# Optimization experiments

Hardware: AMD Instinct MI355X
Metric: run time of the kernel (lower is better)

Reference implementation:

```python
import jax, jax.numpy as jnp
from jax import lax


D_MODEL = 1024
BATCH = 4
SEQ = 4096
DEPTH = 4
DEC_BATCH = 16
DEC_SEQ = 2048

D_ATTN = 512
N_Q_HEADS = 8
N_KV_HEADS = 2
HEAD_DIM = 64
Q_PER_KV = N_Q_HEADS // N_KV_HEADS
KV_DIM = N_KV_HEADS * HEAD_DIM
WINDOW = 128
BLOCK = 128
D_LRU = 512
N_LRU_BLOCKS = 8
LRU_BLOCK = D_LRU // N_LRU_BLOCKS
CONV_WIDTH = 4
CONV_PAD_LEFT = 2
CONV_PAD_RIGHT = CONV_WIDTH - 1 - CONV_PAD_LEFT
LRU_C = 8.0
N_DIR = 2
D_MIX = D_ATTN + D_LRU
D_IN = D_ATTN + 2 * KV_DIM + 2 * D_LRU
D_FF = ((8 * D_MODEL + 2) // 3 + 255) // 256 * 256
N_MOD = 6
EPS = 1e-6


def rmsnorm(x, g):
    xf = x.astype(jnp.float32)
    y = xf * lax.rsqrt(jnp.mean(xf * xf, axis=-1, keepdims=True) + EPS)
    return (y * g.astype(jnp.float32)).astype(x.dtype)


def alibi_slopes():
    h = jnp.arange(N_Q_HEADS, dtype=jnp.float32) + 1.0
    return jnp.exp2(-8.0 * h / N_Q_HEADS)


def banded_attention(q, k, v, sink):
    B, S = q.shape[0], q.shape[1]
    nb = S // BLOCK
    f32 = jnp.float32
    qb = q.astype(f32).reshape(B, nb, BLOCK, N_KV_HEADS, Q_PER_KV, HEAD_DIM)
    pad = ((0, 0), (BLOCK, BLOCK), (0, 0))
    kp = jnp.pad(k.astype(f32), pad).reshape(B, nb + 2, BLOCK, N_KV_HEADS, HEAD_DIM)
    vp = jnp.pad(v.astype(f32), pad).reshape(B, nb + 2, BLOCK, N_KV_HEADS, HEAD_DIM)
    kb = jnp.concatenate([kp[:, :-2], kp[:, 1:-1], kp[:, 2:]], axis=2)
    vb = jnp.concatenate([vp[:, :-2], vp[:, 1:-1], vp[:, 2:]], axis=2)
    scores = jnp.einsum('bnqkgd,bnskd->bnkgqs', qb, kb) * (HEAD_DIM ** -0.5)
    tq = jnp.arange(S).reshape(nb, BLOCK)
    ts = (jnp.arange(nb)[:, None] - 1) * BLOCK + jnp.arange(3 * BLOCK)[None, :]
    dist = jnp.abs(tq[:, :, None] - ts[:, None, :])
    valid = (dist <= WINDOW) & (ts[:, None, :] >= 0) & (ts[:, None, :] < S)
    slopes = alibi_slopes().reshape(N_KV_HEADS, Q_PER_KV)
    bias = -slopes[None, :, :, None, None] * dist[:, None, None].astype(f32)
    logits = jnp.where(valid[None, :, None, None], scores + bias[None], -1e30)
    sink_col = jnp.broadcast_to(
        sink.astype(f32).reshape(N_KV_HEADS, Q_PER_KV)[None, None, :, :, None, None],
        logits.shape[:-1] + (1,))
    p = jax.nn.softmax(jnp.concatenate([logits, sink_col], axis=-1), axis=-1)[..., :-1]
    out = jnp.einsum('bnkgqs,bnskd->bnqkgd', p, vb)
    return out.reshape(B, S, D_ATTN).astype(q.dtype)


def _lin_combine(e1, e2):
    a1, b1 = e1
    a2, b2 = e2
    return a1 * a2, a2 * b1 + b2


def rglru_bidir(x, conv_w, conv_b, w_rg, b_rg, w_ig, b_ig, lam):
    B, S = x.shape[0], x.shape[1]
    f32 = jnp.float32
    xp = jnp.pad(x, ((0, 0), (CONV_PAD_LEFT, CONV_PAD_RIGHT), (0, 0)))
    xc = conv_b
    for j in range(CONV_WIDTH):
        xc = xc + xp[:, j:j + S] * conv_w[j]
    xf = xc.astype(f32)
    xblk = xf.reshape(B, S, N_LRU_BLOCKS, LRU_BLOCK)
    r = jax.nn.sigmoid(jnp.einsum('bsnc,dncm->dbsnm', xblk, w_rg.astype(f32)).reshape(N_DIR, B, S, D_LRU)
                       + b_rg.astype(f32)[:, None, None, :])
    i = jax.nn.sigmoid(jnp.einsum('bsnc,dncm->dbsnm', xblk, w_ig.astype(f32)).reshape(N_DIR, B, S, D_LRU)
                       + b_ig.astype(f32)[:, None, None, :])
    log_a = LRU_C * r * jax.nn.log_sigmoid(lam.astype(f32))[:, None, None, :]
    a = jnp.exp(log_a)
    u = jnp.sqrt(jnp.maximum(1.0 - a * a, 0.0)) * (i * xf[None])
    _, h_fwd = lax.associative_scan(_lin_combine, (a[0], u[0]), axis=1)
    _, h_bwd = lax.associative_scan(_lin_combine, (a[1], u[1]), axis=1, reverse=True)
    return (h_fwd + h_bwd).astype(x.dtype)


def trunk(x, c, w_mod, b_mod, g_norm1, w_in, sink, conv_w, conv_b, w_rg, b_rg, w_ig, b_ig, lam,
          g_attn_out, g_lru_out, w_out, g_norm2, w_ffn_in, w_ffn_out, g_final):
    c_act = jax.nn.silu(c)
    s1 = D_ATTN
    s2 = s1 + KV_DIM
    s3 = s2 + KV_DIM
    s4 = s3 + D_LRU
    for l in range(DEPTH):
        mod = (c_act @ w_mod[l] + b_mod[l])[:, None, :]
        sh1, sc1, gt1, sh2, sc2, gt2 = jnp.split(mod, N_MOD, axis=-1)
        h = rmsnorm(x, g_norm1[l]) * (1.0 + sc1) + sh1
        z = h @ w_in[l]
        q, k, v, xr, gate = jnp.split(z, [s1, s2, s3, s4], axis=-1)
        attn = banded_attention(q, k, v, sink[l])
        lru = rglru_bidir(xr, conv_w[l], conv_b[l], w_rg[l], b_rg[l], w_ig[l], b_ig[l], lam[l])
        lru = lru * jax.nn.gelu(gate)
        mix = jnp.concatenate([rmsnorm(attn, g_attn_out[l]), rmsnorm(lru, g_lru_out[l])], axis=-1)
        x = x + gt1 * (mix @ w_out[l])
        h = rmsnorm(x, g_norm2[l]) * (1.0 + sc2) + sh2
        gu = h @ w_ffn_in[l]
        g_, u_ = jnp.split(gu, 2, axis=-1)
        x = x + gt2 * ((jax.nn.silu(g_) * u_) @ w_ffn_out[l])
    return rmsnorm(x, g_final)


def setup_inputs(seed: int = 0) -> dict:
    key = jax.random.key(seed)
    ks = jax.random.split(key, 32)
    f32 = jnp.float32
    nrm = lambda k, shape, s: jax.random.normal(k, shape, f32) * s
    u = jax.random.uniform(ks[14], (DEPTH, N_DIR, D_LRU), f32, 0.9, 0.999)
    p = u ** (1.0 / LRU_C)
    lam = jnp.log(p) - jnp.log1p(-p)
    return {
        'x_prompt': nrm(ks[0], (BATCH, SEQ, D_MODEL), 1.0),
        'x_sample': nrm(ks[1], (DEC_BATCH, DEC_SEQ, D_MODEL), 1.0),
        'c_prompt': nrm(ks[2], (BATCH, D_MODEL), 1.0),
        'c_sample': nrm(ks[3], (DEC_BATCH, D_MODEL), 1.0),
        'w_mod': nrm(ks[4], (DEPTH, D_MODEL, N_MOD * D_MODEL), 0.5 * D_MODEL ** -0.5),
        'b_mod': nrm(ks[5], (DEPTH, N_MOD * D_MODEL), 0.02),
        'g_norm1': 1.0 + nrm(ks[6], (DEPTH, D_MODEL), 0.02),
        'w_in': nrm(ks[7], (DEPTH, D_MODEL, D_IN), D_MODEL ** -0.5),
        'sink': nrm(ks[8], (DEPTH, N_Q_HEADS), 0.5),
        'conv_w': nrm(ks[9], (DEPTH, CONV_WIDTH, D_LRU), CONV_WIDTH ** -0.5),
        'conv_b': nrm(ks[10], (DEPTH, D_LRU), 0.02),
        'w_rg': nrm(ks[11], (DEPTH, N_DIR, N_LRU_BLOCKS, LRU_BLOCK, LRU_BLOCK), LRU_BLOCK ** -0.5),
        'b_rg': nrm(ks[12], (DEPTH, N_DIR, D_LRU), 0.02),
        'w_ig': nrm(ks[13], (DEPTH, N_DIR, N_LRU_BLOCKS, LRU_BLOCK, LRU_BLOCK), LRU_BLOCK ** -0.5),
        'b_ig': nrm(ks[15], (DEPTH, N_DIR, D_LRU), 0.02),
        'lam': lam,
        'g_attn_out': 1.0 + nrm(ks[16], (DEPTH, D_ATTN), 0.02),
        'g_lru_out': 1.0 + nrm(ks[17], (DEPTH, D_LRU), 0.02),
        'w_out': nrm(ks[18], (DEPTH, D_MIX, D_MODEL), D_MIX ** -0.5),
        'g_norm2': 1.0 + nrm(ks[19], (DEPTH, D_MODEL), 0.02),
        'w_ffn_in': nrm(ks[20], (DEPTH, D_MODEL, 2 * D_FF), D_MODEL ** -0.5),
        'w_ffn_out': nrm(ks[21], (DEPTH, D_FF, D_MODEL), D_FF ** -0.5),
        'g_final': 1.0 + nrm(ks[22], (D_MODEL,), 0.02),
    }


def reference(x_prompt, x_sample, c_prompt, c_sample, w_mod, b_mod, g_norm1, w_in, sink, conv_w, conv_b,
              w_rg, b_rg, w_ig, b_ig, lam, g_attn_out, g_lru_out, w_out, g_norm2, w_ffn_in, w_ffn_out, g_final):
    y_prompt = trunk(x_prompt, c_prompt, w_mod, b_mod, g_norm1, w_in, sink, conv_w, conv_b, w_rg, b_rg,
                     w_ig, b_ig, lam, g_attn_out, g_lru_out, w_out, g_norm2, w_ffn_in, w_ffn_out, g_final)
    y_sample = trunk(x_sample, c_sample, w_mod, b_mod, g_norm1, w_in, sink, conv_w, conv_b, w_rg, b_rg,
                     w_ig, b_ig, lam, g_attn_out, g_lru_out, w_out, g_norm2, w_ffn_in, w_ffn_out, g_final)
    return (y_prompt, y_sample)
```

## Files before the change

### kernel.hip

```cpp
#include <hip/hip_runtime.h>
#include <hip/hip_cooperative_groups.h>
#include <cstdio>
#include <cstdint>
namespace cg = cooperative_groups;

constexpr int MTOK = 49152, DM = 1024, DIN = 1792, DFF = 2816, NFI = 5632, NLAYER = 4, NB = 20, NMODC = 6144;
constexpr float EPS = 1e-6f, LOG2E = 1.4426950408889634f;
__device__ __forceinline__ int row_batch(int row) { return row < 16384 ? (row >> 12) : 4 + ((row - 16384) >> 11); }
__device__ __forceinline__ int batch_row0(int b) { return b < 4 ? b * 4096 : 16384 + (b - 4) * 2048; }
__device__ __forceinline__ int batch_len(int b) { return b < 4 ? 4096 : 2048; }
namespace pg8 {
#define PG8_LAS __attribute__((address_space(3)))
typedef unsigned short bf16_t;
typedef short bf16x8 __attribute__((ext_vector_type(8)));
typedef float f32x4 __attribute__((ext_vector_type(4)));
typedef unsigned u32x4 __attribute__((ext_vector_type(4)));
constexpr int BM = 256, BK = 64, HALF = 128, HTB = HALF * BK * 2  , STAGE_BYTES = 8 * HTB, NXCD = 8, WGM = 8;

__host__ __device__ __forceinline__ int lds_byte(int r, int c) { const int st = (r >> 4) * 2 + (c >> 5), rr = r & 15, cc = c & 31, ob = rr * 64 + cc * 2; return st * 1024 + (ob ^ (((ob >> 9) & 1) << 5)); }
__host__ __device__ __forceinline__ void stage_rc(int b, int& R, int& C) { const int st = b / 1024, sb = b % 1024, swz = sb ^ (((sb >> 9) & 1) << 5); R = (st >> 1) * 16 + swz / 64; C = (st & 1) * 32 + (swz % 64) / 2; }
__host__ __device__ __forceinline__ int perm32(int rho) { const int n = rho >> 4, i = rho & 15; return 8 * (i >> 2) + 4 * n + (i & 3); }

struct Unit { int pm, pn; };
struct Gemm { const bf16_t* A; const bf16_t* Bt; int M, N, K; };

struct StaticOrder {
    int nM, nN, nwg, G, c;
    __host__ __device__ void init(int M, int N, int G_, int c_) { nM = M / BM; nN = N / BM; nwg = nM * nN; G = G_; c = c_; }
    __host__ __device__ bool next(int i, Unit& u) const {
        const long L = (long)i * G + c; if (L >= nwg) return false;
        int wgid = (int)L; { const int q = nwg / NXCD, r = nwg % NXCD, xcd = wgid % NXCD, off = wgid / NXCD; wgid = (xcd < r ? xcd * (q + 1) : r * (q + 1) + (xcd - r) * q) + off; }
        const int nig = WGM * nN, gid = wgid / nig, fm = gid * WGM, gsz = (nM - fm) < WGM ? (nM - fm) : WGM;
        u.pm = fm + ((wgid % nig) % gsz); u.pn = (wgid % nig) / gsz; return true;
    }
    __device__ __forceinline__ void a_ready(const Unit&) const {}
    __device__ __forceinline__ void done(const Unit&) const {}
};

__device__ __forceinline__ unsigned cvt_pk_bf16(float lo, float hi) { unsigned r; asm("v_cvt_pk_bf16_f32 %0, %1, %2" : "=v"(r) : "v"(lo), "v"(hi)); return r; }
__device__ __forceinline__ float row_rstd(const float* rowsq, int row) {
    float s = 0.f;
#pragma unroll
    for (int p = 0; p < 16; ++p) s += rowsq[(size_t)p * MTOK + row];
    return rsqrtf(s * (1.0f / DM) + EPS);
}
struct EpiZ {
    static constexpr bool PERM = true, AFTER_DRAIN = false;
    bf16_t* O; int ldc; const float* rowsq; const float* shw;
    __device__ __forceinline__ void operator()(const f32x4 (&acc)[2][2][4][2], const Unit& u, int wr, int wc, int fr, int fq) const {
        const int row0 = u.pm * BM + wr * 64 + fr; const int b = row_batch(u.pm * BM);
        const int col0 = u.pn * BM + wc * 32 + 8 * fq;
        f32x4 bv[2][2];
#pragma unroll
        for (int bj = 0; bj < 2; ++bj)
#pragma unroll
            for (int n = 0; n < 2; ++n) bv[bj][n] = *(const f32x4*)(shw + (size_t)b * ldc + col0 + bj * HALF + 4 * n);
#pragma unroll
        for (int ai = 0; ai < 2; ++ai)
#pragma unroll
            for (int m = 0; m < 4; ++m) { const int row = row0 + ai * HALF + m * 16; const float rs = row_rstd(rowsq, row);
                bf16_t* rowp = O + (size_t)row * ldc + col0;
#pragma unroll
                for (int bj = 0; bj < 2; ++bj) { const f32x4 v0 = acc[ai][bj][m][0] * rs + bv[bj][0], v1 = acc[ai][bj][m][1] * rs + bv[bj][1];
                    u32x4 w; w.x = cvt_pk_bf16(v0[0], v0[1]); w.y = cvt_pk_bf16(v0[2], v0[3]); w.z = cvt_pk_bf16(v1[0], v1[1]); w.w = cvt_pk_bf16(v1[2], v1[3]);
                    *(u32x4*)(rowp + bj * HALF) = w; } }
    }
};
struct EpiSwiGLU {
    static constexpr bool PERM = true, AFTER_DRAIN = false;
    bf16_t* O; const float* rowsq; const float* shw;
    __device__ __forceinline__ void operator()(const f32x4 (&acc)[2][2][4][2], const Unit& u, int wr, int wc, int fr, int fq) const {
        const int row0 = u.pm * BM + wr * 64 + fr; const int b = row_batch(u.pm * BM);
        const int col0 = u.pn * BM + wc * 32 + 8 * fq, ocol = u.pn * HALF + wc * 32 + 8 * fq;
        f32x4 bv[2][2];
#pragma unroll
        for (int bj = 0; bj < 2; ++bj)
#pragma unroll
            for (int n = 0; n < 2; ++n) bv[bj][n] = *(const f32x4*)(shw + (size_t)b * NFI + col0 + bj * HALF + 4 * n);
#pragma unroll
        for (int ai = 0; ai < 2; ++ai)
#pragma unroll
            for (int m = 0; m < 4; ++m) { const int row = row0 + ai * HALF + m * 16; const float rs = row_rstd(rowsq, row);
                float o[8];
#pragma unroll
                for (int n = 0; n < 2; ++n) { const f32x4 g = acc[ai][0][m][n] * rs + bv[0][n], uu = acc[ai][1][m][n] * rs + bv[1][n];
#pragma unroll
                    for (int j = 0; j < 4; ++j) { const float s = __builtin_amdgcn_rcpf(1.0f + __builtin_amdgcn_exp2f(-LOG2E * g[j])); o[4 * n + j] = g[j] * s * uu[j]; } }
                u32x4 w; w.x = cvt_pk_bf16(o[0], o[1]); w.y = cvt_pk_bf16(o[2], o[3]); w.z = cvt_pk_bf16(o[4], o[5]); w.w = cvt_pk_bf16(o[6], o[7]);
                *(u32x4*)(O + (size_t)row * DFF + ocol) = w; }
    }
};
struct EpiRes {
    static constexpr bool PERM = true, AFTER_DRAIN = false;
    float* x; const float* gt; const float* gn; const float* sc; bf16_t* hb; float* rowsq_out;
    __device__ __forceinline__ void operator()(const f32x4 (&acc)[2][2][4][2], const Unit& u, int wr, int wc, int fr, int fq) const {
        const int row0 = u.pm * BM + wr * 64 + fr; const int b = row_batch(u.pm * BM);
        const int col0 = u.pn * BM + wc * 32 + 8 * fq;
        f32x4 gv[2][2], mv[2][2];
#pragma unroll
        for (int bj = 0; bj < 2; ++bj)
#pragma unroll
            for (int n = 0; n < 2; ++n) { const int c = col0 + bj * HALF + 4 * n; gv[bj][n] = *(const f32x4*)(gt + (size_t)b * NMODC + c);
                if (hb) { const f32x4 g4 = *(const f32x4*)(gn + c), s4 = *(const f32x4*)(sc + (size_t)b * NMODC + c); mv[bj][n] = g4 * (s4 + 1.0f); } else mv[bj][n] = (f32x4){0.f, 0.f, 0.f, 0.f}; }
#pragma unroll
        for (int ai = 0; ai < 2; ++ai)
#pragma unroll
            for (int m = 0; m < 4; ++m) { const int row = row0 + ai * HALF + m * 16; float* xp = x + (size_t)row * DM + col0; float ss = 0.f;
#pragma unroll
                for (int bj = 0; bj < 2; ++bj) { f32x4 xn[2];
#pragma unroll
                    for (int n = 0; n < 2; ++n) { const f32x4 xv = *(const f32x4*)(xp + bj * HALF + 4 * n); xn[n] = xv + gv[bj][n] * acc[ai][bj][m][n];
                        *(f32x4*)(xp + bj * HALF + 4 * n) = xn[n]; ss += (xn[n][0] * xn[n][0] + xn[n][1] * xn[n][1]) + (xn[n][2] * xn[n][2] + xn[n][3] * xn[n][3]); }
                    if (hb) { const f32x4 h0 = xn[0] * mv[bj][0], h1 = xn[1] * mv[bj][1];
                        u32x4 w; w.x = cvt_pk_bf16(h0[0], h0[1]); w.y = cvt_pk_bf16(h0[2], h0[3]); w.z = cvt_pk_bf16(h1[0], h1[1]); w.w = cvt_pk_bf16(h1[2], h1[3]);
                        *(u32x4*)(hb + (size_t)row * DM + col0 + bj * HALF) = w; } }
                ss += __shfl_xor(ss, 16); ss += __shfl_xor(ss, 32);
                if (fq == 0) rowsq_out[(size_t)(u.pn * 4 + wc) * MTOK + row] = ss; }
    }
};

template <class Epi, class Sched, bool ALIGN_EPI = false, bool SP2 = false>
__device__ __forceinline__ void gemm_phase(PG8_LAS unsigned char* lds, const Gemm g, const Sched& S, const Epi& E) {
    int tid_ = threadIdx.x; asm volatile("" : "+v"(tid_)); const int tid = tid_, wid = __builtin_amdgcn_readfirstlane(tid >> 6), lane = tid & 63, wr = wid >> 2, wc = wid & 3, fr = lane & 15, fq = lane >> 4;
    const int K = g.K, nt = K / BK;
    unsigned voffA[2], voffB[2];
#pragma unroll
    for (int i = 0; i < 2; ++i) { int R, C; stage_rc(tid * 16 + i * 8192, R, C); const int Rb = Epi::PERM ? ((R & ~31) + perm32(R & 31)) : R;
        voffA[i] = (unsigned)(R * K + C) * 2u; voffB[i] = (unsigned)(Rb * K + C) * 2u; }
    const size_t kstep = (size_t)(BK * 2);
    const size_t hstep = (size_t)HALF * K * 2;
    const size_t tstep = 2 * hstep;
    const unsigned ldsw = (unsigned)wid * 1024u;
    const int aoff = lds_byte(wr * 64 + fr, fq * 8), boff = lds_byte(wc * 32 + fr, fq * 8);
#define PG8_SA(b, h) (((b) * 2 + (h)) * HTB)
#define PG8_SB(b, h) ((4 + (b) * 2 + (h)) * HTB)
#define PG8_STAGE(bufoff, gbase, voff) do { _Pragma("unroll") for (int _i = 0; _i < 2; ++_i) \
        __builtin_amdgcn_global_load_lds((const unsigned*)((const char*)(gbase) + (voff)[_i]), (PG8_LAS unsigned*)(lds + (bufoff) + ldsw + _i * 8192), 16, 0, 0); } while (0)
#define PG8_LDA(dst, b, h) do { _Pragma("unroll") for (int m = 0; m < 4; ++m) _Pragma("unroll") for (int k = 0; k < 2; ++k) dst[m][k] = *(const PG8_LAS bf16x8*)(lds + PG8_SA(b, h) + aoff + m * 2048 + k * 1024); } while (0)
#define PG8_LDB(dst, b, h) do { _Pragma("unroll") for (int n = 0; n < 2; ++n) _Pragma("unroll") for (int k = 0; k < 2; ++k) dst[n][k] = *(const PG8_LAS bf16x8*)(lds + PG8_SB(b, h) + boff + n * 2048 + k * 1024); } while (0)
#define PG8_MMA(ai, bj, At, Bt) do { __builtin_amdgcn_s_setprio(1); _Pragma("unroll") for (int m = 0; m < 4; ++m) _Pragma("unroll") for (int n = 0; n < 2; ++n) _Pragma("unroll") for (int k = 0; k < 2; ++k) \
        acc[ai][bj][m][n] = __builtin_amdgcn_mfma_f32_16x16x32_bf16(Bt[n][k], At[m][k], acc[ai][bj][m][n], 0, 0, 0); __builtin_amdgcn_s_setprio(0); } while (0)
#define PG8_WAIT_V(n) asm volatile("s_waitcnt vmcnt(" #n ")" ::: "memory")
#define PG8_WAIT_L(n) asm volatile("s_waitcnt lgkmcnt(" #n ")" ::: "memory")
#define PG8_BAR __builtin_amdgcn_s_barrier()
#define PG8_SCHED __builtin_amdgcn_sched_barrier(0)
    Unit cur, nxt; int ui = 0;
    if (!S.next(0, cur)) return;
    f32x4 acc[2][2][4][2];
#pragma unroll
    for (int a = 0; a < 2; ++a)
#pragma unroll
        for (int b = 0; b < 2; ++b)
#pragma unroll
            for (int m = 0; m < 4; ++m)
#pragma unroll
                for (int n = 0; n < 2; ++n) acc[a][b][m][n] = (f32x4){0.f, 0.f, 0.f, 0.f};
    bf16x8 At[4][2], B0[2][2], B1[2][2];
    const char* cA = (const char*)g.A + (size_t)cur.pm * tstep; const char* cB = (const char*)g.Bt + (size_t)cur.pn * tstep;
    S.a_ready(cur);
    if constexpr (SP2) {
        PG8_STAGE(PG8_SB(0, 0), cB, voffB); PG8_STAGE(PG8_SB(0, 1), cB + hstep, voffB); PG8_STAGE(PG8_SA(0, 0), cA, voffA); PG8_STAGE(PG8_SA(0, 1), cA + hstep, voffA);
        if (wr == 1) PG8_BAR;
        PG8_WAIT_V(2); PG8_BAR;
        PG8_STAGE(PG8_SB(1, 0), cB + kstep, voffB); PG8_STAGE(PG8_SA(1, 0), cA + kstep, voffA); PG8_STAGE(PG8_SB(1, 1), cB + hstep + kstep, voffB);
        PG8_WAIT_V(6); PG8_BAR;
    } else {
        PG8_STAGE(PG8_SB(0, 0), cB, voffB); PG8_STAGE(PG8_SA(0, 0), cA, voffA); PG8_STAGE(PG8_SB(0, 1), cB + hstep, voffB); PG8_STAGE(PG8_SA(0, 1), cA + hstep, voffA);
        if (wr == 1) PG8_BAR;
        PG8_WAIT_V(4); PG8_BAR;
        PG8_STAGE(PG8_SB(1, 0), cB + kstep, voffB); PG8_STAGE(PG8_SA(1, 0), cA + kstep, voffA); PG8_STAGE(PG8_SB(1, 1), cB + hstep + kstep, voffB);
        PG8_WAIT_V(6); PG8_BAR;
    }
    for (;;) {
        const bool has_next = S.next(ui + 1, nxt);
        const char* nA = has_next ? (const char*)g.A + (size_t)nxt.pm * tstep : cA; const char* nB = has_next ? (const char*)g.Bt + (size_t)nxt.pn * tstep : cB;
        for (int t = 0; t < nt; t += 2) {
            const bool last = (t == nt - 2);
            const char* a1 = cA + (size_t)(t + 1) * kstep;
            const char* a2 = last ? nA : cA + (size_t)(t + 2) * kstep; const char* b2 = last ? nB : cB + (size_t)(t + 2) * kstep;
            const char* a3 = a2 + kstep; const char* b3 = b2 + kstep;
            if (last && has_next) S.a_ready(nxt);
            if constexpr (SP2) {
            PG8_LDB(B0, 0, 0); PG8_LDB(B1, 0, 1); PG8_SCHED; PG8_LDA(At, 0, 0); PG8_STAGE(PG8_SA(1, 1), a1 + hstep, voffA);
            PG8_WAIT_V(8); PG8_WAIT_L(0); PG8_BAR; PG8_MMA(0, 0, At, B0); PG8_MMA(0, 1, At, B1); PG8_BAR; PG8_SCHED;
            PG8_LDA(At, 0, 1); PG8_STAGE(PG8_SB(0, 0), b2, voffB); PG8_STAGE(PG8_SB(0, 1), b2 + hstep, voffB); PG8_STAGE(PG8_SA(0, 0), a2, voffA);
            PG8_WAIT_V(8); PG8_WAIT_L(0); PG8_BAR; PG8_MMA(1, 0, At, B0); PG8_MMA(1, 1, At, B1); PG8_BAR; PG8_SCHED;
            PG8_LDB(B0, 1, 0); PG8_LDB(B1, 1, 1); PG8_SCHED; PG8_LDA(At, 1, 0); PG8_STAGE(PG8_SA(0, 1), a2 + hstep, voffA);
            PG8_WAIT_V(8); PG8_WAIT_L(0); PG8_BAR; PG8_MMA(0, 0, At, B0); PG8_MMA(0, 1, At, B1); PG8_BAR; PG8_SCHED;
            PG8_LDA(At, 1, 1); PG8_STAGE(PG8_SB(1, 0), b3, voffB); PG8_STAGE(PG8_SB(1, 1), b3 + hstep, voffB); PG8_STAGE(PG8_SA(1, 0), a3, voffA);
            PG8_WAIT_V(8); PG8_WAIT_L(0); PG8_BAR; PG8_MMA(1, 0, At, B0); PG8_MMA(1, 1, At, B1); PG8_BAR; PG8_SCHED;
            } else {
            PG8_LDB(B0, 0, 0); PG8_SCHED; PG8_LDA(At, 0, 0); PG8_STAGE(PG8_SA(1, 1), a1 + hstep, voffA);
            PG8_WAIT_L(8); PG8_BAR; PG8_WAIT_L(0); PG8_MMA(0, 0, At, B0); PG8_BAR; PG8_SCHED;
            PG8_LDB(B1, 0, 1); PG8_STAGE(PG8_SB(0, 0), b2, voffB);
            PG8_BAR; PG8_WAIT_L(0); PG8_MMA(0, 1, At, B1); PG8_BAR;
            PG8_LDA(At, 0, 1); PG8_STAGE(PG8_SA(0, 0), a2, voffA);
            PG8_BAR; PG8_WAIT_L(0); PG8_MMA(1, 0, At, B0); PG8_BAR; PG8_SCHED;
            PG8_STAGE(PG8_SB(0, 1), b2 + hstep, voffB);
            PG8_WAIT_V(6); PG8_BAR; PG8_MMA(1, 1, At, B1); PG8_BAR;
            PG8_LDB(B0, 1, 0); PG8_SCHED; PG8_LDA(At, 1, 0); PG8_STAGE(PG8_SA(0, 1), a2 + hstep, voffA);
// ... 177 lines not shown
                p0 = __builtin_amdgcn_mfma_f32_32x32x16_bf16(k0f, qf, p0, 0, 0, 0);
                p1 = __builtin_amdgcn_mfma_f32_32x32x16_bf16(k1f, qf, p1, 0, 0, 0);
            }
            int dbase = t0 + 32 * qt + r32 - kb * 64 - 4 * hi; asm volatile("" : "+v"(dbase));
            float bm = -1e30f;
#pragma unroll
            for (int r = 0; r < 16; ++r) { const int dd = dbase - ((r & 3) + 8 * (r >> 2));
                int d_0 = dd; d_0 = d_0 < 0 ? -d_0 : d_0; int d_1 = dd - 32; d_1 = d_1 < 0 ? -d_1 : d_1;
                const float v0 = d_0 <= 128 ? p0[r] * sc2 - slope2 * (float)d_0 : -1e30f, v1 = d_1 <= 128 ? p1[r] * sc2 - slope2 * (float)d_1 : -1e30f;
                p0[r] = v0; p1[r] = v1; bm = fmaxf(bm, fmaxf(v0, v1)); }
            bm = fmaxf(bm, __shfl_xor(bm, 32));
            const float mn = fmaxf(mrun[qt], bm), alpha = fexp2(mrun[qt] - mn); mrun[qt] = mn;
            float ls = 0.f;
#pragma unroll
            for (int r = 0; r < 16; ++r) { p0[r] = fexp2(p0[r] - mn); p1[r] = fexp2(p1[r] - mn); ls += p0[r] + p1[r]; }
            lrun[qt] = lrun[qt] * alpha + ls;
#pragma unroll
            for (int dh = 0; dh < 2; ++dh)
#pragma unroll
                for (int r = 0; r < 16; ++r) o[qt][dh][r] *= alpha;
            __builtin_amdgcn_sched_barrier(0);
            bf16x8 pf[4];
            pf[0] = pack8(p0[0], p0[1], p0[2], p0[3], p0[4], p0[5], p0[6], p0[7]); pf[1] = pack8(p0[8], p0[9], p0[10], p0[11], p0[12], p0[13], p0[14], p0[15]);
            pf[2] = pack8(p1[0], p1[1], p1[2], p1[3], p1[4], p1[5], p1[6], p1[7]); pf[3] = pack8(p1[8], p1[9], p1[10], p1[11], p1[12], p1[13], p1[14], p1[15]);
#pragma unroll
            for (int ks = 0; ks < 4; ++ks)
#pragma unroll
                for (int dh = 0; dh < 2; ++dh) {
                    LAS const unsigned char* vp = Vl + (kv * 64 + 32 * dh + r32) * KPITCH + (16 * ks + 4 * hi) * 2;
                    const u32x2 a = *(LAS const u32x2*)vp, c = *(LAS const u32x2*)(vp + 16);
                    const u32x4 vv = {a.x, a.y, c.x, c.y};
                    o[qt][dh] = __builtin_amdgcn_mfma_f32_32x32x16_bf16(__builtin_bit_cast(bf16x8, vv), pf[ks], o[qt][dh], 0, 0, 0);
                }
        }
    }
#undef ATT_LOAD
    LDS_WAIT();
#pragma unroll
    for (int qt = 0; qt < 2; ++qt) { const float lt = lrun[qt] + __shfl_xor(lrun[qt], 32), inv = 1.0f / lt;
#pragma unroll
        for (int dh = 0; dh < 2; ++dh)
#pragma unroll
            for (int r4 = 0; r4 < 4; ++r4) { u32x2 w; w.x = cvt_pk_bf16(o[qt][dh][4 * r4] * inv, o[qt][dh][4 * r4 + 1] * inv); w.y = cvt_pk_bf16(o[qt][dh][4 * r4 + 2] * inv, o[qt][dh][4 * r4 + 3] * inv);
                *(LAS u32x2*)(Yl + (32 * qt + r32) * YPITCH + (h * 64 + 32 * dh + 8 * r4 + 4 * hi) * 2) = w; } }
    __syncthreads();
    rms_store(Yl, g_l, mix + (size_t)row0 * DM);
    __syncthreads();
}

struct LruP { const float *conv_w, *conv_b, *b_rg, *b_ig, *lam, *g_lru; const bf16_t* wg; };
template <int DIR> __device__ __forceinline__ void scan32(const f32x16& A, const f32x16& U, float& c, float& Atot, int hi, float (&hsv)[16]) {
    float Ag[4], Hg[4], oA[4], oH[4], cin[4];
#pragma unroll
    for (int gi = 0; gi < 4; ++gi) { const float a0 = A[4 * gi], a1 = A[4 * gi + 1], a2 = A[4 * gi + 2], a3 = A[4 * gi + 3], u0 = U[4 * gi], u1 = U[4 * gi + 1], u2 = U[4 * gi + 2], u3 = U[4 * gi + 3];
        Ag[gi] = (a0 * a1) * (a2 * a3); float hh;
        if (DIR == 0) { hh = u0; hh = a1 * hh + u1; hh = a2 * hh + u2; hh = a3 * hh + u3; } else { hh = u3; hh = a2 * hh + u2; hh = a1 * hh + u1; hh = a0 * hh + u0; }
        Hg[gi] = hh; oA[gi] = __shfl_xor(Ag[gi], 32); oH[gi] = __shfl_xor(hh, 32); }
#pragma unroll
    for (int g_ = 0; g_ < 4; ++g_) { const int gi = DIR == 0 ? g_ : 3 - g_;
        const float AE = hi ? oA[gi] : Ag[gi], HE = hi ? oH[gi] : Hg[gi], AO = hi ? Ag[gi] : oA[gi], HO = hi ? Hg[gi] : oH[gi];
        float ce, co;
        if (DIR == 0) { ce = c; c = AE * c + HE; co = c; c = AO * c + HO; } else { co = c; c = AO * c + HO; ce = c; c = AE * c + HE; }
        cin[gi] = hi ? co : ce; Atot *= AE * AO; }
#pragma unroll
    for (int gi = 0; gi < 4; ++gi) { float hh = cin[gi];
#pragma unroll
        for (int j_ = 0; j_ < 4; ++j_) { const int j = DIR == 0 ? j_ : 3 - j_; hh = A[4 * gi + j] * hh + U[4 * gi + j]; hsv[4 * gi + j] += hh; } }
}
template <bool FINAL> __device__ __forceinline__ void lru_unit(int cgi, const bf16_t* __restrict__ z, bf16_t* mix, const LruP P, f32x2* agg, LAS unsigned char* lds) {
    const int tid = opaque_tid(), lane = tid & 63, r32 = lane & 31, hi = lane >> 5, w = __builtin_amdgcn_readfirstlane(tid >> 6), c0 = 64 * w;
    const int row0 = cgi * 64, b = row_batch(row0), S = batch_len(b), seq0 = batch_row0(b), t0 = row0 - seq0, ch = t0 >> 6, nch = S >> 6, chunkbase = cgi - ch;
    LAS unsigned char* XC = lds + w * 9216; LAS unsigned char* Yl = lds + 73728;
    {
        const int cc = c0 + lane; const float cb = P.conv_b[cc], w0 = P.conv_w[cc], w1 = P.conv_w[512 + cc], w2 = P.conv_w[1024 + cc], w3 = P.conv_w[1536 + cc];
        const bf16_t* zp = z + (size_t)seq0 * DIN + 768 + cc;
#define XLD(t) (((t) >= 0 && (t) < S) ? bf2f(zp[(size_t)(t) * DIN]) : 0.f)
        float a0 = XLD(t0 - 2), a1 = XLD(t0 - 1), a2 = XLD(t0);
#pragma unroll 16
        for (int t = 0; t < 64; ++t) { const float a3 = XLD(t0 + t + 1); const float xc = cb + w0 * a0 + w1 * a1 + w2 * a2 + w3 * a3;
            *(LAS unsigned short*)(XC + t * KPITCH + lane * 2) = (unsigned short)(cvt_pk_bf16(xc, 0.f) & 0xffffu); a0 = a1; a1 = a2; a2 = a3; }
#undef XLD
        LDS_WAIT();
    }
#pragma unroll 1
    for (int mt = 0; mt < 2; ++mt) {
        const int chn = c0 + 32 * mt + r32;
        float hs[2][16];
#pragma unroll
        for (int s = 0; s < 2; ++s)
#pragma unroll
            for (int r = 0; r < 16; ++r) hs[s][r] = 0.f;
#pragma unroll
        for (int dir = 0; dir < 2; ++dir) {
            __builtin_amdgcn_sched_barrier(0);
            const float brg = P.b_rg[dir * 512 + chn], big = P.b_ig[dir * 512 + chn];
            const float lamv = P.lam[dir * 512 + chn], clam = -8.0f * log1pf(expf(-lamv)) * LOG2E;
            float c = 0.f, Atot = 1.f;
            if (FINAL) {
                if (dir == 0) { for (int j = 0; j < ch; ++j) { const f32x2 ah = agg[((size_t)(chunkbase + j) * 2 + 0) * 512 + chn]; c = ah.x * c + ah.y; } }
                else { for (int j = nch - 1; j > ch; --j) { const f32x2 ah = agg[((size_t)(chunkbase + j) * 2 + 1) * 512 + chn]; c = ah.x * c + ah.y; } }
            }
            const bf16_t* wr_ = P.wg + ((size_t)((dir * 2 + 0) * 8 + w) * 64 + 32 * mt + r32) * 64 + hi * 8;
            const bf16_t* wi_ = P.wg + ((size_t)((dir * 2 + 1) * 8 + w) * 64 + 32 * mt + r32) * 64 + hi * 8;
            bf16x8 bfr[4], bfi[4];
#pragma unroll
            for (int ks = 0; ks < 4; ++ks) { bfr[ks] = *(const bf16x8*)(wr_ + ks * 16); bfi[ks] = *(const bf16x8*)(wi_ + ks * 16); }
#pragma unroll
            for (int si = 0; si < 2; ++si) { const int s = dir ? 1 - si : si;
                __builtin_amdgcn_sched_barrier(0);
                f32x16 accr, acci;
#pragma unroll
                for (int r = 0; r < 16; ++r) { accr[r] = 0.f; acci[r] = 0.f; }
#pragma unroll
                for (int ks = 0; ks < 4; ++ks) { const bf16x8 af = *(LAS const bf16x8*)(XC + (32 * s + r32) * KPITCH + (16 * ks + 8 * hi) * 2);
                    accr = __builtin_amdgcn_mfma_f32_32x32x16_bf16(af, bfr[ks], accr, 0, 0, 0); acci = __builtin_amdgcn_mfma_f32_32x32x16_bf16(af, bfi[ks], acci, 0, 0, 0); }
#pragma unroll
                for (int r = 0; r < 16; ++r) { const float xv = bf2f(*(LAS const unsigned short*)(XC + (32 * s + crow(r, hi)) * KPITCH + (32 * mt + r32) * 2));
                    const float rr = fsigmoid(accr[r] + brg), ii = fsigmoid(acci[r] + big), a = fexp2(rr * clam);
                    accr[r] = a; acci[r] = sqrtf(fmaxf(1.0f - a * a, 0.f)) * ii * xv; }
                if (dir == 0) scan32<0>(accr, acci, c, Atot, hi, hs[s]); else scan32<1>(accr, acci, c, Atot, hi, hs[s]);
            }
            if (!FINAL) { if (hi == 0) agg[((size_t)cgi * 2 + dir) * 512 + chn] = (f32x2){Atot, c}; }
        }
        if (FINAL) {
#pragma unroll
            for (int s = 0; s < 2; ++s) { __builtin_amdgcn_sched_barrier(0);
#pragma unroll
                for (int r = 0; r < 16; ++r) { const int t = 32 * s + crow(r, hi); const float gte = bf2f(z[(size_t)(row0 + t) * DIN + 1280 + chn]);
                    const float ge = gte * frcp(1.0f + fexp2(-LOG2E * 1.5957691216f * (gte + 0.044715f * gte * gte * gte)));
                    *(LAS unsigned short*)(Yl + t * YPITCH + chn * 2) = (unsigned short)(cvt_pk_bf16(hs[s][r] * ge, 0.f) & 0xffffu); } }
        }
    }
    if (FINAL) {
        __syncthreads();
        rms_store(Yl, P.g_lru, mix + (size_t)row0 * DM + 512);
        __syncthreads();
    }
}

#ifndef EN_P0
#define EN_P0 1
#endif
#ifndef EN_P1
#define EN_P1 1
#endif
#ifndef EN_G1
#define EN_G1 1
#endif
#ifndef EN_G2
#define EN_G2 1
#endif
#ifndef EN_G3
#define EN_G3 1
#endif
#ifndef EN_G4
#define EN_G4 1
#endif
#ifndef EN_ATT
#define EN_ATT 1
#endif
#ifndef EN_LRUA
#define EN_LRUA 1
#endif
#ifndef EN_LRUB
#define EN_LRUB 1
#endif
__global__ void __launch_bounds__(512, 2) fwd_megakernel(Args a) {
    extern __shared__ __attribute__((aligned(16))) unsigned char lds_raw[];
    LAS unsigned char* lds = (LAS unsigned char*)lds_raw;
    cg::grid_group grid = cg::this_grid();
    const int G = gridDim.x, bx = blockIdx.x, NGW = G * 8;
#define PHASE_IDS() const int tid = opaque_tid(), lane = tid & 63, wave = __builtin_amdgcn_readfirstlane(tid >> 6), gw = bx * 8 + wave; (void)lane; (void)gw
    unsigned char* ws = a.ws;
    bf16_t* Wt_in = (bf16_t*)(ws + WS_WIN); bf16_t* Wt_out = (bf16_t*)(ws + WS_WOUT); bf16_t* Wt_fi = (bf16_t*)(ws + WS_WFI); bf16_t* Wt_fo = (bf16_t*)(ws + WS_WFO);
    bf16_t* Wg = (bf16_t*)(ws + WS_WG); float* mod = (float*)(ws + WS_MOD); float* shw1 = (float*)(ws + WS_SHW1); float* shw2 = (float*)(ws + WS_SHW2);
    float* rsq1 = (float*)(ws + WS_RSQ1); float* rsq2 = (float*)(ws + WS_RSQ2); f32x2* agg = (f32x2*)(ws + WS_AGG);
    bf16_t* hb = (bf16_t*)(ws + WS_HB); bf16_t* zb = (bf16_t*)(ws + WS_Z); bf16_t* mix = (bf16_t*)(ws + WS_MIX); bf16_t* hid = (bf16_t*)(ws + WS_HID);
    float* xres = a.out;

    if (EN_P0) {
        PHASE_IDS();
        LAS float* vl = (LAS float*)lds; LAS float* red = (LAS float*)(lds + 81920);
        if (bx < 384) {
            for (int i = tid; i < NB * 1024; i += 512) { const int b = i >> 10, k = i & 1023; const float v = b < 4 ? a.in[2][b * 1024 + k] : a.in[3][(b - 4) * 1024 + k];
                vl[k * NB + b] = v * fsigmoid(v); }
            __syncthreads();
            for (int it = bx; it < 384; it += G) { const int l = it / 96, chk = it % 96;
                gemv20_item(a.in[4] + (size_t)l * DM * NMODC, NMODC, chk * 64, vl, red, mod + (size_t)l * NB * NMODC, NMODC, chk * 64, a.in[5] + (size_t)l * NMODC); }
        }
        __syncthreads();
        LAS float* scr = (LAS float*)(lds + wave * 8448);
        constexpr int I_IN = 16 * 56, I_OUT = 16 * 32, I_FI = 16 * 176, I_FO = 44 * 32, I_L = I_IN + I_OUT + I_FI + I_FO;
        for (int it = gw; it < NLAYER * I_L; it += NGW) { const int l = it / I_L; int r = it % I_L;
            if (r < I_IN) { transpose_item<0>(a.in[7] + (size_t)l * DM * DIN, DM, DIN, Wt_in + (size_t)l * DIN * DM, scr, r, lane); continue; } r -= I_IN;
            if (r < I_OUT) { transpose_item<0>(a.in[18] + (size_t)l * DM * DM, DM, DM, Wt_out + (size_t)l * DM * DM, scr, r, lane); continue; } r -= I_OUT;
            if (r < I_FI) { transpose_item<1>(a.in[20] + (size_t)l * DM * NFI, DM, NFI, Wt_fi + (size_t)l * NFI * DM, scr, r, lane); continue; } r -= I_FI;
            transpose_item<0>(a.in[21] + (size_t)l * DFF * DM, DFF, DM, Wt_fo + (size_t)l * DM * DFF, scr, r, lane); }
        for (int i = bx * 512 + tid; i < NLAYER * 2 * 2 * 8 * 64 * 64; i += G * 512) { const int c = i & 63, m = (i >> 6) & 63, blk = (i >> 12) & 7, gate = (i >> 15) & 1, dir = (i >> 16) & 1, l = i >> 17;
            const float* src = gate ? a.in[13] : a.in[11]; const float v = src[((size_t)((l * 2 + dir) * 8 + blk) * 64 + c) * 64 + m];
            Wg[i] = (bf16_t)(cvt_pk_bf16(v, 0.f) & 0xffffu); }
    }
    grid.sync();
    if (EN_P1) {
        PHASE_IDS();
        LAS float* vl = (LAS float*)lds; LAS float* red = (LAS float*)(lds + 81920);
        for (int it = bx; it < NLAYER * 116; it += G) { const int l = it / 116, r = it % 116, which = r >= 28 ? 1 : 0, chk = which ? r - 28 : r;
            const float* src = mod + (size_t)l * NB * NMODC + (which ? 3072 : 0);
            for (int i = tid; i < NB * 1024; i += 512) { const int b = i >> 10, k = i & 1023; vl[k * NB + b] = src[(size_t)b * NMODC + k]; }
            __syncthreads();
            if (!which) gemv20_item(a.in[7] + (size_t)l * DM * DIN, DIN, chk * 64, vl, red, shw1 + (size_t)l * NB * DIN, DIN, chk * 64, nullptr);
            else { const int n0 = chk * 64, sc_ = ((n0 >> 7) & 1) * DFF + (n0 >> 8) * 128 + (n0 & 127);
                gemv20_item(a.in[20] + (size_t)l * DM * NFI, NFI, sc_, vl, red, shw2 + (size_t)l * NB * NFI, NFI, n0, nullptr); }
        }
        for (int row = gw; row < MTOK; row += NGW) {
            const float* xr = row < 16384 ? a.in[0] + (size_t)row * DM : a.in[1] + (size_t)(row - 16384) * DM; const int b = row_batch(row);
            f32x4 v[4]; float ss = 0.f;
#pragma unroll
            for (int j = 0; j < 4; ++j) { v[j] = ((const f32x4*)xr)[64 * j + lane]; ss += (v[j][0] * v[j][0] + v[j][1] * v[j][1]) + (v[j][2] * v[j][2] + v[j][3] * v[j][3]); }
            ss = wave_sum(ss);
#pragma unroll
            for (int j = 0; j < 4; ++j) { const int col = (64 * j + lane) * 4; ((f32x4*)(xres + (size_t)row * DM))[64 * j + lane] = v[j];
                const f32x4 g4 = *(const f32x4*)(a.in[6] + col), s4 = *(const f32x4*)(mod + (size_t)b * NMODC + 1024 + col); const f32x4 hv = v[j] * g4 * (s4 + 1.0f);
                u32x2 w2; w2.x = cvt_pk_bf16(hv[0], hv[1]); w2.y = cvt_pk_bf16(hv[2], hv[3]); *(u32x2*)(hb + (size_t)row * DM + col) = w2; }
            if (lane < 16) rsq1[(size_t)lane * MTOK + row] = lane == 0 ? ss : 0.f;
        }
    }
    grid.sync();
#pragma unroll 1
    for (int l = 0; l < NLAYER; ++l) {
        const float* modl = mod + (size_t)l * NB * NMODC;
        if (EN_G1) {
            pg8::Gemm g{hb, Wt_in + (size_t)l * DIN * DM, MTOK, DIN, DM}; pg8::StaticOrder S; S.init(MTOK, DIN, G, bx);
            pg8::EpiZ E{zb, DIN, rsq1, shw1 + (size_t)l * NB * DIN};
            pg8::gemm_phase<pg8::EpiZ, pg8::StaticOrder, true, true>(lds, g, S, E);
        }
        grid.sync();
        if (EN_ATT || EN_LRUA) {
            LruP P{a.in[9] + (size_t)l * 4 * 512, a.in[10] + (size_t)l * 512, a.in[12] + (size_t)l * 1024, a.in[14] + (size_t)l * 1024, a.in[15] + (size_t)l * 1024, a.in[17] + (size_t)l * 512, Wg + (size_t)l * 2 * 2 * 8 * 64 * 64};
            for (int u = bx; u < 1536; u += G) { if (u < 768) { if (EN_ATT) attn_unit(u, zb, mix, a.in[8] + l * 8, a.in[16] + (size_t)l * 512, lds); } else { if (EN_LRUA) lru_unit<false>(u - 768, zb, mix, P, agg, lds); } }
        }
        grid.sync();
        if (EN_LRUB) {
            LruP P{a.in[9] + (size_t)l * 4 * 512, a.in[10] + (size_t)l * 512, a.in[12] + (size_t)l * 1024, a.in[14] + (size_t)l * 1024, a.in[15] + (size_t)l * 1024, a.in[17] + (size_t)l * 512, Wg + (size_t)l * 2 * 2 * 8 * 64 * 64};
            for (int u = bx; u < 768; u += G) lru_unit<true>(u, zb, mix, P, agg, lds);
        }
        grid.sync();
        if (EN_G2) {
            pg8::Gemm g{mix, Wt_out + (size_t)l * DM * DM, MTOK, DM, DM}; pg8::StaticOrder S; S.init(MTOK, DM, G, bx);
            pg8::EpiRes E{xres, modl + 2048, a.in[19] + (size_t)l * DM, modl + 4096, hb, rsq2};
            pg8::gemm_phase<pg8::EpiRes, pg8::StaticOrder, true, true>(lds, g, S, E);
        }
        grid.sync();
        if (EN_G3) {
            pg8::Gemm g{hb, Wt_fi + (size_t)l * NFI * DM, MTOK, NFI, DM}; pg8::StaticOrder S; S.init(MTOK, NFI, G, bx);
            pg8::EpiSwiGLU E{hid, rsq2, shw2 + (size_t)l * NB * NFI};
            pg8::gemm_phase<pg8::EpiSwiGLU, pg8::StaticOrder, true, true>(lds, g, S, E);
        }
        grid.sync();
        if (EN_G4) {
            const bool last = (l == NLAYER - 1);
            pg8::Gemm g{hid, Wt_fo + (size_t)l * DM * DFF, MTOK, DM, DFF}; pg8::StaticOrder S; S.init(MTOK, DM, G, bx);
            pg8::EpiRes E{xres, modl + 5120, last ? a.in[6] : a.in[6] + (size_t)(l + 1) * DM, last ? modl + 1024 : modl + (size_t)NB * NMODC + 1024, last ? (bf16_t*)nullptr : hb, rsq1};
            pg8::gemm_phase<pg8::EpiRes, pg8::StaticOrder, true, true>(lds, g, S, E);
        }
        grid.sync();
    }
    PHASE_IDS();
    for (int row = gw; row < MTOK; row += NGW) {
        float s = lane < 16 ? rsq1[(size_t)lane * MTOK + row] : 0.f; s = wave_sum(s);
        const float rs = rsqrtf(s * (1.0f / DM) + EPS);
        f32x4* xr = (f32x4*)(xres + (size_t)row * DM);
#pragma unroll
        for (int j = 0; j < 4; ++j) { const f32x4 v = xr[64 * j + lane], g4 = ((const f32x4*)a.in[22])[64 * j + lane]; xr[64 * j + lane] = v * rs * g4; }
    }
}

extern "C" void kernel_launch(void* const* d_in, const int* in_sizes, int n_in, void* d_out, int out_size, void* d_ws, size_t ws_size, hipStream_t stream) {
    static int grid = 0;
    if (grid == 0) {
        int dev = 0, cus = 0, per_cu = 0;
        (void)hipGetDevice(&dev);
        (void)hipDeviceGetAttribute(&cus, hipDeviceAttributeMultiprocessorCount, dev);
        (void)hipFuncSetAttribute((const void*)fwd_megakernel, hipFuncAttributeMaxDynamicSharedMemorySize, LDS_BYTES);
        (void)hipOccupancyMaxActiveBlocksPerMultiprocessor(&per_cu, (const void*)fwd_megakernel, 512, LDS_BYTES);
        (void)hipGetLastError();
        grid = cus > 0 ? cus : 256;
        if (n_in != 23 || ws_size < WS_END) { fprintf(stderr, "kernel_launch: unexpected n_in %d / ws %zu\n", n_in, ws_size); }
    }
    Args a{};
    for (int i = 0; i < 23; ++i) a.in[i] = (const float*)d_in[i];
    a.out = (float*)d_out; a.ws = (unsigned char*)d_ws;
    void* args[] = {&a};
    hipError_t e = hipLaunchCooperativeKernel((const void*)fwd_megakernel, dim3(grid), dim3(512), args, LDS_BYTES, stream);
    if (e != hipSuccess) fprintf(stderr, "cooperative launch failed: %s (grid %d)\n", hipGetErrorString(e), grid);
}
```

Measured before the change: 8.657 ms.

## Batch epilogue rstd/residual loads and precompute LRU carries cooperatively in LDS

GEMM epilogues now gather the per-row sum-of-squares partials for all eight rows at once, split across lanes and reduced with shuffles, instead of each lane reading all sixteen partials serially per row. The residual epilogue prefetches x for two rows before computing. The final LRU pass computes chunk carries once per wave with strided coalesced loads into LDS rather than per-channel serial loops, and uses the hardware sqrt intrinsic. Repetition macros are added for profiling, but they default to one, so the default path is unchanged.

After: 7.298 ms. 15.7% less time.

```diff
diff --git a/kernel.hip b/kernel.hip
--- a/kernel.hip
+++ b/kernel.hip
@@ -38,11 +38,15 @@
 };
 
 __device__ __forceinline__ unsigned cvt_pk_bf16(float lo, float hi) { unsigned r; asm("v_cvt_pk_bf16_f32 %0, %1, %2" : "=v"(r) : "v"(lo), "v"(hi)); return r; }
-__device__ __forceinline__ float row_rstd(const float* rowsq, int row) {
-    float s = 0.f;
-#pragma unroll
-    for (int p = 0; p < 16; ++p) s += rowsq[(size_t)p * MTOK + row];
-    return rsqrtf(s * (1.0f / DM) + EPS);
+__device__ __forceinline__ void rows_rstd(const float* rowsq, int row0, int fq, float (&rs)[8]) {
+    float part[8][4];
+#pragma unroll
+    for (int g = 0; g < 8; ++g)
+#pragma unroll
+        for (int p = 0; p < 4; ++p) part[g][p] = rowsq[(size_t)(fq * 4 + p) * MTOK + row0 + (g >> 2) * HALF + (g & 3) * 16];
+    asm volatile("" ::: "memory");
+#pragma unroll
+    for (int g = 0; g < 8; ++g) { float s = (part[g][0] + part[g][1]) + (part[g][2] + part[g][3]); s += __shfl_xor(s, 16); s += __shfl_xor(s, 32); rs[g] = rsqrtf(s * (1.0f / DM) + EPS); }
 }
 struct EpiZ {
     static constexpr bool PERM = true, AFTER_DRAIN = false;
@@ -55,10 +59,11 @@
         for (int bj = 0; bj < 2; ++bj)
 #pragma unroll
             for (int n = 0; n < 2; ++n) bv[bj][n] = *(const f32x4*)(shw + (size_t)b * ldc + col0 + bj * HALF + 4 * n);
+        float rsv[8]; rows_rstd(rowsq, row0, fq, rsv);
 #pragma unroll
         for (int ai = 0; ai < 2; ++ai)
 #pragma unroll
-            for (int m = 0; m < 4; ++m) { const int row = row0 + ai * HALF + m * 16; const float rs = row_rstd(rowsq, row);
+            for (int m = 0; m < 4; ++m) { const int row = row0 + ai * HALF + m * 16; const float rs = rsv[ai * 4 + m];
                 bf16_t* rowp = O + (size_t)row * ldc + col0;
 #pragma unroll
                 for (int bj = 0; bj < 2; ++bj) { const f32x4 v0 = acc[ai][bj][m][0] * rs + bv[bj][0], v1 = acc[ai][bj][m][1] * rs + bv[bj][1];
@@ -77,10 +82,11 @@
         for (int bj = 0; bj < 2; ++bj)
 #pragma unroll
             for (int n = 0; n < 2; ++n) bv[bj][n] = *(const f32x4*)(shw + (size_t)b * NFI + col0 + bj * HALF + 4 * n);
+        float rsv[8]; rows_rstd(rowsq, row0, fq, rsv);
 #pragma unroll
         for (int ai = 0; ai < 2; ++ai)
 #pragma unroll
-            for (int m = 0; m < 4; ++m) { const int row = row0 + ai * HALF + m * 16; const float rs = row_rstd(rowsq, row);
+            for (int m = 0; m < 4; ++m) { const int row = row0 + ai * HALF + m * 16; const float rs = rsv[ai * 4 + m];
                 float o[8];
 #pragma unroll
                 for (int n = 0; n < 2; ++n) { const f32x4 g = acc[ai][0][m][n] * rs + bv[0][n], uu = acc[ai][1][m][n] * rs + bv[1][n];
@@ -103,19 +109,28 @@
             for (int n = 0; n < 2; ++n) { const int c = col0 + bj * HALF + 4 * n; gv[bj][n] = *(const f32x4*)(gt + (size_t)b * NMODC + c);
                 if (hb) { const f32x4 g4 = *(const f32x4*)(gn + c), s4 = *(const f32x4*)(sc + (size_t)b * NMODC + c); mv[bj][n] = g4 * (s4 + 1.0f); } else mv[bj][n] = (f32x4){0.f, 0.f, 0.f, 0.f}; }
 #pragma unroll
-        for (int ai = 0; ai < 2; ++ai)
-#pragma unroll
-            for (int m = 0; m < 4; ++m) { const int row = row0 + ai * HALF + m * 16; float* xp = x + (size_t)row * DM + col0; float ss = 0.f;
+        for (int ap = 0; ap < 4; ++ap) { const int ai = ap >> 1, m0 = (ap & 1) * 2;
+            f32x4 xv[2][2][2];
+#pragma unroll
+            for (int mm = 0; mm < 2; ++mm)
+#pragma unroll
+                for (int bj = 0; bj < 2; ++bj)
+#pragma unroll
+                    for (int n = 0; n < 2; ++n) xv[mm][bj][n] = *(const f32x4*)(x + (size_t)(row0 + ai * HALF + (m0 + mm) * 16) * DM + col0 + bj * HALF + 4 * n);
+            asm volatile("" ::: "memory");
+#pragma unroll
+            for (int mm = 0; mm < 2; ++mm) { const int m = m0 + mm; const int row = row0 + ai * HALF + m * 16; float* xp = x + (size_t)row * DM + col0; float ss = 0.f;
 #pragma unroll
                 for (int bj = 0; bj < 2; ++bj) { f32x4 xn[2];
 #pragma unroll
-                    for (int n = 0; n < 2; ++n) { const f32x4 xv = *(const f32x4*)(xp + bj * HALF + 4 * n); xn[n] = xv + gv[bj][n] * acc[ai][bj][m][n];
+                    for (int n = 0; n < 2; ++n) { xn[n] = xv[mm][bj][n] + gv[bj][n] * acc[ai][bj][m][n];
                         *(f32x4*)(xp + bj * HALF + 4 * n) = xn[n]; ss += (xn[n][0] * xn[n][0] + xn[n][1] * xn[n][1]) + (xn[n][2] * xn[n][2] + xn[n][3] * xn[n][3]); }
                     if (hb) { const f32x4 h0 = xn[0] * mv[bj][0], h1 = xn[1] * mv[bj][1];
                         u32x4 w; w.x = cvt_pk_bf16(h0[0], h0[1]); w.y = cvt_pk_bf16(h0[2], h0[3]); w.z = cvt_pk_bf16(h1[0], h1[1]); w.w = cvt_pk_bf16(h1[2], h1[3]);
                         *(u32x4*)(hb + (size_t)row * DM + col0 + bj * HALF) = w; } }
                 ss += __shfl_xor(ss, 16); ss += __shfl_xor(ss, 32);
                 if (fq == 0) rowsq_out[(size_t)(u.pn * 4 + wc) * MTOK + row] = ss; }
+        }
     }
 };
 
@@ -459,6 +474,17 @@
 #undef XLD
         LDS_WAIT();
     }
+    LAS float* CAR = (LAS float*)(lds + 140288) + w * 128;
+    if (FINAL) {
+        const int cc = c0 + lane; float cf = 0.f, cbk = 0.f;
+        const f32x2* ap = agg + (size_t)chunkbase * 1024 + cc;
+#pragma unroll 8
+        for (int j = 0; j < ch; ++j) { const f32x2 ah = ap[(size_t)j * 1024]; cf = ah.x * cf + ah.y; }
+#pragma unroll 8
+        for (int j = nch - 1; j > ch; --j) { const f32x2 ah = ap[(size_t)j * 1024 + 512]; cbk = ah.x * cbk + ah.y; }
+        CAR[lane] = cf; CAR[64 + lane] = cbk;
+        LDS_WAIT();
+    }
 #pragma unroll 1
     for (int mt = 0; mt < 2; ++mt) {
         const int chn = c0 + 32 * mt + r32;
@@ -473,10 +499,7 @@
             const float brg = P.b_rg[dir * 512 + chn], big = P.b_ig[dir * 512 + chn];
             const float lamv = P.lam[dir * 512 + chn], clam = -8.0f * log1pf(expf(-lamv)) * LOG2E;
             float c = 0.f, Atot = 1.f;
-            if (FINAL) {
-                if (dir == 0) { for (int j = 0; j < ch; ++j) { const f32x2 ah = agg[((size_t)(chunkbase + j) * 2 + 0) * 512 + chn]; c = ah.x * c + ah.y; } }
-                else { for (int j = nch - 1; j > ch; --j) { const f32x2 ah = agg[((size_t)(chunkbase + j) * 2 + 1) * 512 + chn]; c = ah.x * c + ah.y; } }
-            }
+            if (FINAL) c = CAR[dir * 64 + 32 * mt + r32];
             const bf16_t* wr_ = P.wg + ((size_t)((dir * 2 + 0) * 8 + w) * 64 + 32 * mt + r32) * 64 + hi * 8;
             const bf16_t* wi_ = P.wg + ((size_t)((dir * 2 + 1) * 8 + w) * 64 + 32 * mt + r32) * 64 + hi * 8;
             bf16x8 bfr[4], bfi[4];
@@ -494,7 +517,7 @@
 #pragma unroll
                 for (int r = 0; r < 16; ++r) { const float xv = bf2f(*(LAS const unsigned short*)(XC + (32 * s + crow(r, hi)) * KPITCH + (32 * mt + r32) * 2));
                     const float rr = fsigmoid(accr[r] + brg), ii = fsigmoid(acci[r] + big), a = fexp2(rr * clam);
-                    accr[r] = a; acci[r] = sqrtf(fmaxf(1.0f - a * a, 0.f)) * ii * xv; }
+                    accr[r] = a; acci[r] = __builtin_amdgcn_sqrtf(fmaxf(1.0f - a * a, 0.f)) * ii * xv; }
                 if (dir == 0) scan32<0>(accr, acci, c, Atot, hi, hs[s]); else scan32<1>(accr, acci, c, Atot, hi, hs[s]);
             }
             if (!FINAL) { if (hi == 0) agg[((size_t)cgi * 2 + dir) * 512 + chn] = (f32x2){Atot, c}; }
@@ -541,6 +564,27 @@
 #endif
 #ifndef EN_LRUB
 #define EN_LRUB 1
+#endif
+#ifndef REP_P0
+#define REP_P0 1
+#endif
+#ifndef REP_P1
+#define REP_P1 1
+#endif
+#ifndef REP_G1
+#define REP_G1 1
+#endif
+#ifndef REP_G3
+#define REP_G3 1
+#endif
+#ifndef REP_ATT
+#define REP_ATT 1
+#endif
+#ifndef REP_LRUA
+#define REP_LRUA 1
+#endif
+#ifndef REP_LRUB
+#define REP_LRUB 1
 #endif
 __global__ void __launch_bounds__(512, 2) fwd_megakernel(Args a) {
     extern __shared__ __attribute__((aligned(16))) unsigned char lds_raw[];
@@ -555,7 +599,7 @@
     bf16_t* hb = (bf16_t*)(ws + WS_HB); bf16_t* zb = (bf16_t*)(ws + WS_Z); bf16_t* mix = (bf16_t*)(ws + WS_MIX); bf16_t* hid = (bf16_t*)(ws + WS_HID);
     float* xres = a.out;
 
-    if (EN_P0) {
+    for (int rep_ = 0; rep_ < REP_P0; ++rep_) {
         PHASE_IDS();
         LAS float* vl = (LAS float*)lds; LAS float* red = (LAS float*)(lds + 81920);
         if (bx < 384) {
@@ -578,7 +622,7 @@
             Wg[i] = (bf16_t)(cvt_pk_bf16(v, 0.f) & 0xffffu); }
     }
     grid.sync();
-    if (EN_P1) {
+    for (int rep_ = 0; rep_ < REP_P1; ++rep_) {
         PHASE_IDS();
         LAS float* vl = (LAS float*)lds; LAS float* red = (LAS float*)(lds + 81920);
         for (int it = bx; it < NLAYER * 116; it += G) { const int l = it / 116, r = it % 116, which = r >= 28 ? 1 : 0, chk = which ? r - 28 : r;
@@ -606,7 +650,7 @@
 #pragma unroll 1
     for (int l = 0; l < NLAYER; ++l) {
         const float* modl = mod + (size_t)l * NB * NMODC;
-        if (EN_G1) {
+        for (int rep_ = 0; rep_ < REP_G1; ++rep_) {
             pg8::Gemm g{hb, Wt_in + (size_t)l * DIN * DM, MTOK, DIN, DM}; pg8::StaticOrder S; S.init(MTOK, DIN, G, bx);
             pg8::EpiZ E{zb, DIN, rsq1, shw1 + (size_t)l * NB * DIN};
             pg8::gemm_phase<pg8::EpiZ, pg8::StaticOrder, true, true>(lds, g, S, E);
@@ -614,10 +658,10 @@
         grid.sync();
         if (EN_ATT || EN_LRUA) {
             LruP P{a.in[9] + (size_t)l * 4 * 512, a.in[10] + (size_t)l * 512, a.in[12] + (size_t)l * 1024, a.in[14] + (size_t)l * 1024, a.in[15] + (size_t)l * 1024, a.in[17] + (size_t)l * 512, Wg + (size_t)l * 2 * 2 * 8 * 64 * 64};
-            for (int u = bx; u < 1536; u += G) { if (u < 768) { if (EN_ATT) attn_unit(u, zb, mix, a.in[8] + l * 8, a.in[16] + (size_t)l * 512, lds); } else { if (EN_LRUA) lru_unit<false>(u - 768, zb, mix, P, agg, lds); } }
+            for (int u = bx; u < 1536; u += G) { if (u < 768) { for (int rep_ = 0; rep_ < REP_ATT; ++rep_) attn_unit(u, zb, mix, a.in[8] + l * 8, a.in[16] + (size_t)l * 512, lds); } else { for (int rep_ = 0; rep_ < REP_LRUA; ++rep_) lru_unit<false>(u - 768, zb, mix, P, agg, lds); } }
         }
         grid.sync();
-        if (EN_LRUB) {
+        for (int rep_ = 0; rep_ < REP_LRUB; ++rep_) {
             LruP P{a.in[9] + (size_t)l * 4 * 512, a.in[10] + (size_t)l * 512, a.in[12] + (size_t)l * 1024, a.in[14] + (size_t)l * 1024, a.in[15] + (size_t)l * 1024, a.in[17] + (size_t)l * 512, Wg + (size_t)l * 2 * 2 * 8 * 64 * 64};
             for (int u = bx; u < 768; u += G) lru_unit<true>(u, zb, mix, P, agg, lds);
         }
@@ -628,7 +672,7 @@
             pg8::gemm_phase<pg8::EpiRes, pg8::StaticOrder, true, true>(lds, g, S, E);
         }
         grid.sync();
-        if (EN_G3) {
+        for (int rep_ = 0; rep_ < REP_G3; ++rep_) {
             pg8::Gemm g{hb, Wt_fi + (size_t)l * NFI * DM, MTOK, NFI, DM}; pg8::StaticOrder S; S.init(MTOK, NFI, G, bx);
             pg8::EpiSwiGLU E{hid, rsq2, shw2 + (size_t)l * NB * NFI};
             pg8::gemm_phase<pg8::EpiSwiGLU, pg8::StaticOrder, true, true>(lds, g, S, E);
```
